# Performance work log

Hardware: AMD Instinct MI355X
Metric: run time of the kernel (lower is better)

Reference implementation:

```python
import math
import jax, jax.numpy as jnp
from jax import lax


D_MODEL = 2048
BATCH = 2
SEQ = 4096
DEPTH = 4

N_MIXERS = 4
HEAD_DIM = 128
N_SB_HEADS = D_MODEL // HEAD_DIM
N_FOX_HEADS = D_MODEL // HEAD_DIM
SWA_HEAD_DIM = 64
N_SWA_HEADS = D_MODEL // SWA_HEAD_DIM
N_SWA_KV_HEADS = N_SWA_HEADS // 8
WINDOW = 128
MLA_HEADS = D_MODEL // 128
Q_LORA = D_MODEL // 4
KV_LORA = D_MODEL // 8
QK_NOPE = 128
QK_ROPE = 64
V_HEAD = 128
ROPE_THETA = 10000.0
MEM_LEN = 256
MEM_HEADS = 4
MEM_HEAD_DIM = 128
D_FF = ((8 * D_MODEL // 3 + 255) // 256) * 256
CONV_WIDTH = 3
NUM_BUCKETS = 32
MAX_DISTANCE = 128
Q_BLOCK = 128
EPS = 1e-6

SB_W = N_SB_HEADS * HEAD_DIM
FOX_W = N_FOX_HEADS * HEAD_DIM
SWA_W = N_SWA_HEADS * SWA_HEAD_DIM
SWA_KV_W = N_SWA_KV_HEADS * SWA_HEAD_DIM
MLA_W = MLA_HEADS * V_HEAD
MEM_W = MEM_HEADS * MEM_HEAD_DIM


def _n_uses(m):
    return (DEPTH - m + N_MIXERS - 1) // N_MIXERS


def _rmsnorm(x, g):
    x32 = x.astype(jnp.float32)
    y = x32 * lax.rsqrt(jnp.mean(x32 * x32, axis=-1, keepdims=True) + EPS)
    return y.astype(x.dtype) * g


def _to_blocks(a):
    B, H, S = a.shape[:3]
    a = a.reshape((B, H, S // Q_BLOCK, Q_BLOCK) + a.shape[3:])
    return jnp.moveaxis(a, 2, 0)


def _from_blocks(a):
    nb, B, H, qb = a.shape[:4]
    return jnp.moveaxis(a, 0, 2).reshape((B, H, nb * qb) + a.shape[4:])


def _stick_breaking_attention(q, k, v):
    S = q.shape[2]
    scale = q.shape[-1] ** -0.5
    kpos = jnp.arange(S)

    def block(xs):
        qb, i = xs
        qpos = i * Q_BLOCK + jnp.arange(Q_BLOCK)
        z = jnp.einsum('bhqd,bhkd->bhqk', qb, k).astype(jnp.float32) * scale
        strict = kpos[None, :] < qpos[:, None]
        log_keep = jnp.where(strict, jax.nn.log_sigmoid(-z), 0.0)
        log_after = lax.cumsum(log_keep, axis=3, reverse=True) - log_keep
        a = jnp.where(strict, jnp.exp(jax.nn.log_sigmoid(z) + log_after), 0.0)
        return jnp.einsum('bhqk,bhkd->bhqd', a.astype(v.dtype), v)

    out = lax.map(block, (_to_blocks(q), jnp.arange(S // Q_BLOCK)))
    return _from_blocks(out)


def _causal_softmax_attention(q, k, v, log_fcum=None):
    S = q.shape[2]
    scale = q.shape[-1] ** -0.5
    kpos = jnp.arange(S)
    nb = S // Q_BLOCK

    def block(xs):
        qb, i = xs[0], xs[1]
        qpos = i * Q_BLOCK + jnp.arange(Q_BLOCK)
        logits = jnp.einsum('bhqd,bhkd->bhqk', qb, k).astype(jnp.float32) * scale
        if log_fcum is not None:
            logits = logits + (xs[2][..., :, None] - log_fcum[:, :, None, :])
        logits = jnp.where(kpos[None, :] <= qpos[:, None], logits, -jnp.inf)
        p = jax.nn.softmax(logits, axis=-1)
        return jnp.einsum('bhqk,bhkd->bhqd', p.astype(v.dtype), v)

    if log_fcum is None:
        xs = (_to_blocks(q), jnp.arange(nb))
    else:
        xs = (_to_blocks(q), jnp.arange(nb), _to_blocks(log_fcum))
    return _from_blocks(lax.map(block, xs))


def _memory_attention(q_mem, mem_h, w_mem_kv):
    B, S, _ = q_mem.shape
    q = q_mem.reshape(B, S, MEM_HEADS, MEM_HEAD_DIM)
    kv = (mem_h @ w_mem_kv).reshape(B, mem_h.shape[1], 2, MEM_HEADS, MEM_HEAD_DIM)
    logits = jnp.einsum('bshd,bmhd->bhsm', q, kv[:, :, 0]).astype(jnp.float32) * MEM_HEAD_DIM ** -0.5
    p = jax.nn.softmax(logits, axis=-1)
    o = jnp.einsum('bhsm,bmhd->bshd', p.astype(q.dtype), kv[:, :, 1])
    return o.reshape(B, S, MEM_W)


def _heads(t, n, d):
    B, S, _ = t.shape
    return t.reshape(B, S, n, d).transpose(0, 2, 1, 3)


def _merge_heads(t):
    B, H, S, d = t.shape
    return t.transpose(0, 2, 1, 3).reshape(B, S, H * d)


def _sb_mixer(h, mem_h, w_in, w_mem_kv, w_out):
    q, k, v, q_mem = jnp.split(h @ w_in, [SB_W, 2 * SB_W, 3 * SB_W], axis=-1)
    o = _stick_breaking_attention(_heads(q, N_SB_HEADS, HEAD_DIM), _heads(k, N_SB_HEADS, HEAD_DIM),
                                  _heads(v, N_SB_HEADS, HEAD_DIM))
    o_mem = _memory_attention(q_mem, mem_h, w_mem_kv)
    return jnp.concatenate([_merge_heads(o), o_mem], axis=-1) @ w_out


def _fox_mixer(h, mem_h, w_in, b_f, w_mem_kv, w_out):
    q, k, v, f_logit, q_mem = jnp.split(
        h @ w_in, [FOX_W, 2 * FOX_W, 3 * FOX_W, 3 * FOX_W + N_FOX_HEADS], axis=-1)
    log_f = jax.nn.log_sigmoid((f_logit + b_f).astype(jnp.float32))
    log_fcum = jnp.cumsum(log_f, axis=1).transpose(0, 2, 1)
    o = _causal_softmax_attention(_heads(q, N_FOX_HEADS, HEAD_DIM), _heads(k, N_FOX_HEADS, HEAD_DIM),
                                  _heads(v, N_FOX_HEADS, HEAD_DIM), log_fcum)
    o_mem = _memory_attention(q_mem, mem_h, w_mem_kv)
    return jnp.concatenate([_merge_heads(o), o_mem], axis=-1) @ w_out


def _t5_bucket(dist):
    max_exact = NUM_BUCKETS // 2
    d = jnp.maximum(dist, 1).astype(jnp.float32)
    large = max_exact + (jnp.log(d / max_exact) / math.log(MAX_DISTANCE / max_exact)
                         * (NUM_BUCKETS - max_exact)).astype(jnp.int32)
    return jnp.where(dist < max_exact, dist, jnp.minimum(large, NUM_BUCKETS - 1))


def _swa_mixer(h, mem_h, rel_bias, w_in, sinks, w_mem_kv, w_out):
    B, S, _ = h.shape
    q, k, v, q_mem = jnp.split(h @ w_in, [SWA_W, SWA_W + SWA_KV_W, SWA_W + 2 * SWA_KV_W], axis=-1)
    nb = S // WINDOW
    G = N_SWA_HEADS // N_SWA_KV_HEADS
    qb = q.reshape(B, nb, WINDOW, N_SWA_KV_HEADS, G, SWA_HEAD_DIM)

    def window_keys(t):
        t = jnp.pad(t.reshape(B, S, N_SWA_KV_HEADS, SWA_HEAD_DIM), ((0, 0), (WINDOW, 0), (0, 0), (0, 0)))
        t = t.reshape(B, nb + 1, WINDOW, N_SWA_KV_HEADS, SWA_HEAD_DIM)
        return jnp.concatenate([t[:, :-1], t[:, 1:]], axis=2)

    kw, vw = window_keys(k), window_keys(v)
    logits = jnp.einsum('bnqhgd,bnkhd->bnhgqk', qb, kw).astype(jnp.float32) * SWA_HEAD_DIM ** -0.5
    qi = jnp.arange(WINDOW)[:, None]
    kj = jnp.arange(2 * WINDOW)[None, :]
    dist = WINDOW + qi - kj
    band = (dist >= 0) & (dist < WINDOW)
    real = (jnp.arange(nb)[:, None, None] * WINDOW + kj[None] - WINDOW) >= 0
    mask = band[None] & real
    bias = rel_bias[_t5_bucket(jnp.maximum(dist, 0))]
    bias = bias.transpose(2, 0, 1).reshape(N_SWA_KV_HEADS, G, WINDOW, 2 * WINDOW)
    logits = jnp.where(mask[None, :, None, None], logits + bias.astype(jnp.float32), -jnp.inf)
    sink = sinks.reshape(N_SWA_KV_HEADS, G)[None, None, :, :, None, None].astype(jnp.float32)
    m = jnp.maximum(jnp.max(logits, axis=-1, keepdims=True), sink)
    p = jnp.exp(logits - m)
    w = p / (jnp.sum(p, axis=-1, keepdims=True) + jnp.exp(sink - m))
    o = jnp.einsum('bnhgqk,bnkhd->bnqhgd', w.astype(vw.dtype), vw).reshape(B, S, SWA_W)
    o_mem = _memory_attention(q_mem, mem_h, w_mem_kv)
    return jnp.concatenate([o, o_mem], axis=-1) @ w_out


def _rope(x, positions):
    half = x.shape[-1] // 2
    inv_freq = ROPE_THETA ** (-jnp.arange(half, dtype=jnp.float32) / half)
    ang = positions.astype(jnp.float32)[:, :, None, None] * inv_freq
    cos, sin = jnp.cos(ang).astype(x.dtype), jnp.sin(ang).astype(x.dtype)
    x1, x2 = x[..., :half], x[..., half:]
    return jnp.concatenate([x1 * cos - x2 * sin, x2 * cos + x1 * sin], axis=-1)


def _mla_mixer(h, mem_h, positions, w_in, q_norm, w_uq, kv_norm, w_ukv, w_mem_kv, w_out):
    B, S, _ = h.shape
    c_q, c_kv, k_rope, q_mem = jnp.split(
        h @ w_in, [Q_LORA, Q_LORA + KV_LORA, Q_LORA + KV_LORA + QK_ROPE], axis=-1)
    q = (_rmsnorm(c_q, q_norm) @ w_uq).reshape(B, S, MLA_HEADS, QK_NOPE + QK_ROPE)
    kv = (_rmsnorm(c_kv, kv_norm) @ w_ukv).reshape(B, S, MLA_HEADS, QK_NOPE + V_HEAD)
    q_nope, q_pe = jnp.split(q, [QK_NOPE], axis=-1)
    k_nope, v = jnp.split(kv, [QK_NOPE], axis=-1)
    q_pe = _rope(q_pe, positions)
    k_pe = _rope(k_rope[:, :, None, :], positions)
    q = jnp.concatenate([q_nope, q_pe], axis=-1)
    k = jnp.concatenate([k_nope, jnp.broadcast_to(k_pe, (B, S, MLA_HEADS, QK_ROPE))], axis=-1)
    o = _causal_softmax_attention(q.transpose(0, 2, 1, 3), k.transpose(0, 2, 1, 3), v.transpose(0, 2, 1, 3))
    o_mem = _memory_attention(q_mem, mem_h, w_mem_kv)
    return jnp.concatenate([_merge_heads(o), o_mem], axis=-1) @ w_out


def _conv_ffn(h, w_up, conv_w, conv_b, w_down):
    S = h.shape[1]
    u = h @ w_up
    up = jnp.pad(u, ((0, 0), (CONV_WIDTH - 1, 0), (0, 0)))
    c = conv_b
    for tap in range(CONV_WIDTH):
        c = c + conv_w[tap] * up[:, tap:tap + S]
    gate, val = jnp.split(c, [D_FF], axis=-1)
    return (jax.nn.silu(gate) * val) @ w_down


def setup_inputs(seed: int = 0) -> dict:
    key = jax.random.key(seed)
    ks = iter(jax.random.split(key, 32))
    f32 = jnp.float32

    def w(shape, fan_in):
        return jax.random.normal(next(ks), shape, f32) * fan_in ** -0.5

    def gain(shape):
        return 1.0 + 0.05 * jax.random.normal(next(ks), shape, f32)

    na, nb, nc, nd = _n_uses(0), _n_uses(1), _n_uses(2), _n_uses(3)
    x = jax.random.normal(next(ks), (BATCH, SEQ, D_MODEL), f32)
    mem = jax.random.normal(next(ks), (BATCH, MEM_LEN, D_MODEL), f32)
    positions = (jax.random.randint(next(ks), (BATCH, 1), 0, 1024, dtype=jnp.int32)
                 + jnp.arange(SEQ, dtype=jnp.int32)[None, :])
    rel_bias = 0.5 * jax.random.normal(next(ks), (NUM_BUCKETS, N_SWA_HEADS), f32)
    attn_norm = gain((DEPTH, D_MODEL))
    mem_norm = gain((DEPTH, D_MODEL))
    w_mem_kv = w((DEPTH, D_MODEL, 2 * MEM_W), D_MODEL)
    ffn_norm = gain((DEPTH, D_MODEL))
    ffn_w_up = w((DEPTH, D_MODEL, 2 * D_FF), D_MODEL)
    ffn_conv_w = w((DEPTH, CONV_WIDTH, 2 * D_FF), CONV_WIDTH)
    ffn_conv_b = 0.02 * jax.random.normal(next(ks), (DEPTH, 2 * D_FF), f32)
    ffn_w_down = w((DEPTH, D_FF, D_MODEL), D_FF)
    final_norm = gain((D_MODEL,))
    sb_w_in = w((na, D_MODEL, 3 * SB_W + MEM_W), D_MODEL)
    sb_w_out = w((na, SB_W + MEM_W, D_MODEL), SB_W + MEM_W)
# ... rest of the reference not shown
```

## Files before the change

### kernel.hip

```cpp
#include <hip/hip_runtime.h>
#include <hip/hip_cooperative_groups.h>
#include <cstdio>
#include <cstdint>
namespace cg = cooperative_groups;

#ifndef N_LAUNCH_MODE
#define N_LAUNCH_MODE 1
#endif

#ifndef RESCALE_ALWAYS
#define RESCALE_ALWAYS 1
#endif
#ifndef PROBE_GEMM_REPS
#define PROBE_GEMM_REPS 1
#endif
#ifndef PROBE_SYNC_EXTRA
#define PROBE_SYNC_EXTRA 0
#endif
#ifndef PROBE_ATT_REPS
#define PROBE_ATT_REPS 1
#endif
#define LAS __attribute__((address_space(3)))
typedef unsigned short bf16_t;
typedef short bf16x8 __attribute__((ext_vector_type(8)));
// ... 94 lines not shown
__device__ __forceinline__ XcdBarrier xcd_barrier_post(unsigned* bar, volatile LAS unsigned* st) {
    XcdBarrier b; b.bar = bar; b.x = xb_xcc_id(); b.st = st;
    if (threadIdx.x == 0) (void)xb_add(&bar[XB_XCNT(b.x)], 1u);
    return b;
}
__device__ __forceinline__ void xcd_barrier_complete(unsigned* bar, unsigned x, unsigned& nloc, unsigned& nx) {
    const unsigned G = gridDim.x * gridDim.y * gridDim.z;
    unsigned sum, cnt, mine, sp = 0u;
    for (;;) {
        sum = 0u; cnt = 0u; mine = 0u;
#pragma unroll
        for (unsigned j = 0; j < 16; ++j) { const unsigned c = xb_ld(&bar[XB_XCNT(j)]); sum += c; cnt += (c > 0u) ? 1u : 0u; mine = (j == x) ? c : mine; }
        if (sum == G) break;
        __builtin_amdgcn_s_sleep(1);
        if ((++sp & 255u) == 0u) { if (xb_ld(&bar[XB_TMO])) break; if (sp > XB_SPIN_CAP) { atomicAdd(&bar[XB_TMO], 1u); break; } }
    }
    nloc = mine > 0u ? mine : 1u; nx = cnt > 0u ? cnt : 1u;
}
__device__ __forceinline__ void xcd_barrier(const XcdBarrier& b) {
    asm volatile("s_waitcnt vmcnt(0)" ::: "memory");
    __syncthreads();
    if (threadIdx.x == 0) {
        unsigned* bar = b.bar;
        __builtin_amdgcn_s_waitcnt(0);
        unsigned nloc = b.st[0], nx = b.st[1];
        if (nloc == 0u) { xcd_barrier_complete(bar, b.x, nloc, nx); b.st[0] = nloc; b.st[1] = nx; }
        const unsigned old = xb_add(&bar[XB_XSUB(b.x)], 1u);
        const unsigned gen = old / nloc;
        if (old + 1u == (gen + 1u) * nloc) {
            __builtin_amdgcn_fence(__ATOMIC_RELEASE, "agent");
            asm volatile("s_waitcnt vmcnt(0)" ::: "memory");
            const unsigned og = xb_add(&bar[XB_TOP], 1u);
            const unsigned tg = og / nx;
            if (og + 1u == (tg + 1u) * nx) xb_add(&bar[XB_TOPGEN], 1u);
            else XB_SPIN(xb_ld(&bar[XB_TOPGEN]) == tg, bar);
            __builtin_amdgcn_fence(__ATOMIC_ACQUIRE, "agent");
            xb_add(&bar[XB_XGEN(b.x)], 1u);
            asm volatile("s_waitcnt vmcnt(0)" ::: "memory");
        } else {
            XB_SPIN(xb_ld(&bar[XB_XGEN(b.x)]) == gen, bar);
            __builtin_amdgcn_fence(__ATOMIC_ACQUIRE, "agent");
            asm volatile("s_waitcnt vmcnt(0)" ::: "memory");
        }
    }
    __syncthreads();
}

namespace pg8 {
constexpr int BM = 256, BK = 64, HALF = 128, HTB = HALF * BK * 2, STAGE_BYTES = 8 * HTB, NXCD = 8, WGM = 8;
__device__ __forceinline__ int lds_byte(int r, int c) { const int st = (r >> 4) * 2 + (c >> 5), rr = r & 15, cc = c & 31, ob = rr * 64 + cc * 2; return st * 1024 + (ob ^ (((ob >> 9) & 1) << 5)); }
__device__ __forceinline__ void stage_rc(int b, int& R, int& C) { const int st = b / 1024, sb = b % 1024, swz = sb ^ (((sb >> 9) & 1) << 5); R = (st >> 1) * 16 + swz / 64; C = (st & 1) * 32 + (swz % 64) / 2; }
__device__ __forceinline__ int perm32(int rho) { const int n = rho >> 4, i = rho & 15; return 8 * (i >> 2) + 4 * n + (i & 3); }
struct Unit { int pm, pn, which; };
struct Gemm { const bf16_t* A; const bf16_t* Bt; int M, N, K; const bf16_t* A2; const bf16_t* Bt2; };

struct Order {
    int nM, nN, nwg, G, c, diag, nM2, nN2, nwg2;
    __device__ void init(int M, int N, int G_, int c_, int diag_, int M2 = 0, int N2 = 0) { nM = M / BM; nN = N / BM; nwg = nM * nN; G = G_; c = c_; diag = diag_; nM2 = M2 / BM; nN2 = N2 / BM; nwg2 = nM2 * nN2; }
    static __device__ void tile_map(int wgid, int nM_, int nN_, int nwg_, Unit& u) {
        { const int q = nwg_ / NXCD, r = nwg_ % NXCD, xcd = wgid % NXCD, off = wgid / NXCD; wgid = (xcd < r ? xcd * (q + 1) : r * (q + 1) + (xcd - r) * q) + off; }
        const int nig = WGM * nN_, gid = wgid / nig, fm = gid * WGM, gsz = (nM_ - fm) < WGM ? (nM_ - fm) : WGM;
        u.pm = fm + ((wgid % nig) % gsz); u.pn = (wgid % nig) / gsz;
    }
    __device__ bool next(int i, Unit& u) const {
        u.which = 0;
        if (diag) { const int L = i * G + c; if (L >= 16) return false; const int l = L >> 2; u.pm = 2 * l + (L & 1); u.pn = 2 * l + ((L >> 1) & 1); return true; }
        const long L = (long)i * G + c; if (L >= nwg + nwg2) return false;
        if (L < nwg) tile_map((int)L, nM, nN, nwg, u); else { u.which = 1; tile_map((int)L - nwg, nM2, nN2, nwg2, u); }
        return true;
    }
};

struct Epi {
    int kind, smode; bf16_t* O; float* X; bf16_t* XB; float* ssq; int ldc; LAS unsigned char* lds;
    bf16_t* O2; int ldc2, smode2;
    const float* cw; const float* cb; bf16_t* G; bf16_t* US;
    __device__ __forceinline__ float row_rs(int row, int fq) const {
        const f32x4 a = *(const f32x4*)(ssq + (size_t)row * 32 + fq * 8), b = *(const f32x4*)(ssq + (size_t)row * 32 + fq * 8 + 4);
        float t = ((a[0] + a[1]) + (a[2] + a[3])) + ((b[0] + b[1]) + (b[2] + b[3]));
        t += __shfl_xor(t, 16); t += __shfl_xor(t, 32);
        return rsqrtf(t * (1.f / 2048.f) + 1e-6f);
    }
    static __device__ __forceinline__ unsigned ror1(unsigned x) { return (unsigned)__builtin_amdgcn_update_dpp(0, (int)x, 0x121, 0xf, 0xf, false); }
    static __device__ __forceinline__ unsigned ror2(unsigned x) { return (unsigned)__builtin_amdgcn_update_dpp(0, (int)x, 0x122, 0xf, 0xf, false); }
    __device__ __forceinline__ void ffn_gate(const f32x4 (&acc)[2][2][4][2], const Unit& u, int wr, int wc, int fr, int fq) const {
        unsigned row0 = (unsigned)(u.pm * BM + wr * 64 + fr), ch0 = (unsigned)(u.pn * HALF + wc * 32 + 8 * fq);
        asm volatile("" : "+v"(row0), "+v"(ch0));
        u32x2 pk[2][2][4][2];
#pragma unroll
        for (int h = 0; h < 2; ++h) {
            f32x4 pa[4], pb[4];
#pragma unroll
            for (int i = 0; i < 4; ++i) { const unsigned qo = (row0 + h * HALF + i * 16) * 32u + fq * 8u; pa[i] = *(const f32x4*)(ssq + qo); pb[i] = *(const f32x4*)(ssq + qo + 4u); }
#pragma unroll
            for (int i = 0; i < 4; ++i) { float t = ((pa[i][0] + pa[i][1]) + (pa[i][2] + pa[i][3])) + ((pb[i][0] + pb[i][1]) + (pb[i][2] + pb[i][3]));
                t += __shfl_xor(t, 16); t += __shfl_xor(t, 32); const float rsr = rsqrtf(t * (1.f / 2048.f) + 1e-6f);
#pragma unroll
                for (int bj = 0; bj < 2; ++bj)
#pragma unroll
                    for (int n = 0; n < 2; ++n) { const f32x4 v = acc[h][bj][i][n] * rsr; pk[h][bj][i][n].x = cvt_pk_bf16(v[0], v[1]); pk[h][bj][i][n].y = cvt_pk_bf16(v[2], v[3]); } }
            __builtin_amdgcn_sched_barrier(0);
        }
#pragma unroll
        for (int n = 0; n < 2; ++n) {
            __builtin_amdgcn_sched_barrier(0);
            const unsigned ch = ch0 + 4u * n;
            const f32x4 wg0 = *(const f32x4*)(cw + ch), wg1 = *(const f32x4*)(cw + (11264u + ch)), wg2 = *(const f32x4*)(cw + (22528u + ch)), bg = *(const f32x4*)(cb + ch);
            const f32x4 wv0 = *(const f32x4*)(cw + (5632u + ch)), wv1 = *(const f32x4*)(cw + (16896u + ch)), wv2 = *(const f32x4*)(cw + (28160u + ch)), bv = *(const f32x4*)(cb + (5632u + ch));
#pragma unroll
            for (int ai = 0; ai < 2; ++ai) {
                u32x2 gp = (u32x2){0u, 0u}, vp = gp;
#pragma unroll
                for (int m = 0; m < 4; ++m) {
                    const unsigned row = row0 + ai * HALF + m * 16;
                    const u32x2 gc = pk[ai][0][m][n], vc = pk[ai][1][m][n];
                    u32x2 g1, g2, v1, v2;
#pragma unroll
                    for (int q = 0; q < 2; ++q) {
                        const unsigned a1 = ror1(gc[q]), b1 = ror1(gp[q]), a2 = ror2(gc[q]), b2 = ror2(gp[q]);
                        const unsigned c1 = ror1(vc[q]), d1 = ror1(vp[q]), c2 = ror2(vc[q]), d2 = ror2(vp[q]);
                        g1[q] = fr >= 1 ? a1 : b1; g2[q] = fr >= 2 ? a2 : b2; v1[q] = fr >= 1 ? c1 : d1; v2[q] = fr >= 2 ? c2 : d2;
                    }
                    float o[4];
#pragma unroll
                    for (int j = 0; j < 4; ++j) {
                        const int q = j >> 1; const bool hi = j & 1;
                        const float g0f = hi ? bf_hi(gc[q]) : bf_lo(gc[q]), g1f = hi ? bf_hi(g1[q]) : bf_lo(g1[q]), g2f = hi ? bf_hi(g2[q]) : bf_lo(g2[q]);
                        const float v0f = hi ? bf_hi(vc[q]) : bf_lo(vc[q]), v1f = hi ? bf_hi(v1[q]) : bf_lo(v1[q]), v2f = hi ? bf_hi(v2[q]) : bf_lo(v2[q]);
                        const float cg = bg[j] + wg0[j] * g2f + wg1[j] * g1f + wg2[j] * g0f;
                        const float cv = bv[j] + wv0[j] * v2f + wv1[j] * v1f + wv2[j] * v0f;
                        o[j] = __fdividef(cg, 1.f + __expf(-cg)) * cv;
                    }
                    { u32x2 w; w.x = cvt_pk_bf16(o[0], o[1]); w.y = cvt_pk_bf16(o[2], o[3]); *(u32x2*)(G + (row * 5632u + ch)) = w; }
                    if ((m == 0 && fr < 2) || (m == 3 && fr >= 14)) {
                        const unsigned slot = (m == 0) ? (unsigned)fr : (unsigned)(fr - 12), uo = ((row >> 6) * 4u + slot) * 11264u + ch;
                        *(u32x2*)(US + uo) = gc; *(u32x2*)(US + (uo + 5632u)) = vc;
                    }
                    gp = gc; vp = vc;
                    __builtin_amdgcn_sched_barrier(0);
                }
            }
        }
    }
    template <int KIND> __device__ __forceinline__ void init_acc(f32x4 (&acc)[2][2][4][2], const Unit& u, int wr, int wc, int fr, int fq) const {
        const int row0 = u.pm * BM + wr * 64 + fr, col0 = u.pn * BM + wc * 32 + 8 * fq;
#pragma unroll
        for (int ai = 0; ai < 2; ++ai)
#pragma unroll
            for (int bj = 0; bj < 2; ++bj)
#pragma unroll
                for (int m = 0; m < 4; ++m)
#pragma unroll
                    for (int n = 0; n < 2; ++n) {
                        if (KIND == 1) acc[ai][bj][m][n] = *(const f32x4*)(X + (size_t)(row0 + ai * HALF + m * 16) * ldc + col0 + bj * HALF + 4 * n);
                        else acc[ai][bj][m][n] = (f32x4){0.f, 0.f, 0.f, 0.f};
                    }
    }
    template <int KIND> __device__ __forceinline__ void run(const f32x4 (&acc)[2][2][4][2], const Unit& u, int wr, int wc, int fr, int fq) const {
        const int row0 = u.pm * BM + wr * 64 + fr, col0 = u.pn * BM + wc * 32 + 8 * fq;
        if (KIND == 2) { ffn_gate(acc, u, wr, wc, fr, fq); return; }
        if (KIND == 0) {
            const int sm = u.which ? smode2 : smode, ld = u.which ? ldc2 : ldc; bf16_t* Oo = u.which ? O2 : O;
            LAS float* wsc = (LAS float*)(lds + 131072) + (wr * 4 + wc) * 64;
            if (sm == 2) {
                const int i = fq * 16 + fr, tok = u.pn * BM + wc * 32 + (i & 31) + (i >> 5) * HALF;
                float t = 0.f;
#pragma unroll
                for (int j = 0; j < 8; ++j) { const f32x4 a = *(const f32x4*)(ssq + (size_t)tok * 32 + 4 * j); t += (a[0] + a[1]) + (a[2] + a[3]); }
                wsc[i] = rsqrtf(t * (1.f / 2048.f) + 1e-6f);
                asm volatile("s_waitcnt lgkmcnt(0)" ::: "memory");
            }
            float rs8[8];
            if (sm == 1) {
                f32x4 pa[8], pb[8];
#pragma unroll
                for (int i = 0; i < 8; ++i) { const float* q = ssq + (size_t)(row0 + (i >> 2) * HALF + (i & 3) * 16) * 32 + fq * 8; pa[i] = *(const f32x4*)q; pb[i] = *(const f32x4*)(q + 4); }
#pragma unroll
                for (int i = 0; i < 8; ++i) { float t = ((pa[i][0] + pa[i][1]) + (pa[i][2] + pa[i][3])) + ((pb[i][0] + pb[i][1]) + (pb[i][2] + pb[i][3]));
                    t += __shfl_xor(t, 16); t += __shfl_xor(t, 32); rs8[i] = rsqrtf(t * (1.f / 2048.f) + 1e-6f); }
            } else {
#pragma unroll
                for (int i = 0; i < 8; ++i) rs8[i] = 1.f;
            }
#pragma unroll
            for (int ai = 0; ai < 2; ++ai)
#pragma unroll
                for (int m = 0; m < 4; ++m) { const int row = row0 + ai * HALF + m * 16; bf16_t* rowp = Oo + (size_t)row * ld + col0;
                    const float rsr = rs8[ai * 4 + m];
#pragma unroll
                    for (int bj = 0; bj < 2; ++bj) { f32x4 v0 = acc[ai][bj][m][0] * rsr, v1 = acc[ai][bj][m][1] * rsr;
                        if (sm == 2) { const f32x4 q0 = *(const LAS f32x4*)(wsc + bj * 32 + 8 * fq), q1 = *(const LAS f32x4*)(wsc + bj * 32 + 8 * fq + 4); v0 = v0 * q0; v1 = v1 * q1; }
                        u32x4 w; w.x = cvt_pk_bf16(v0[0], v0[1]); w.y = cvt_pk_bf16(v0[2], v0[3]); w.z = cvt_pk_bf16(v1[0], v1[1]); w.w = cvt_pk_bf16(v1[2], v1[3]);
                        *(u32x4*)(rowp + bj * HALF) = w; } }
            if (sm == 2) asm volatile("s_waitcnt lgkmcnt(0)" ::: "memory");
        } else {
#pragma unroll
            for (int ai = 0; ai < 2; ++ai)
#pragma unroll
                for (int m = 0; m < 4; ++m) { const int row = row0 + ai * HALF + m * 16; float* rowp = X + (size_t)row * ldc + col0; bf16_t* bp = XB + (size_t)row * ldc + col0;
                    float ss = 0.f;
#pragma unroll
                    for (int bj = 0; bj < 2; ++bj) {
                        f32x4* p0 = (f32x4*)(rowp + bj * HALF); f32x4* p1 = (f32x4*)(rowp + bj * HALF + 4);
                        const f32x4 v0 = acc[ai][bj][m][0], v1 = acc[ai][bj][m][1];
                        *p0 = v0; *p1 = v1;
                        ss += (v0[0] * v0[0] + v0[1] * v0[1]) + (v0[2] * v0[2] + v0[3] * v0[3]) + (v1[0] * v1[0] + v1[1] * v1[1]) + (v1[2] * v1[2] + v1[3] * v1[3]);
                        u32x4 w; w.x = cvt_pk_bf16(v0[0], v0[1]); w.y = cvt_pk_bf16(v0[2], v0[3]); w.z = cvt_pk_bf16(v1[0], v1[1]); w.w = cvt_pk_bf16(v1[2], v1[3]);
                        *(u32x4*)(bp + bj * HALF) = w;
                    }
                    ss += __shfl_xor(ss, 16); ss += __shfl_xor(ss, 32);
                    if (fq == 0) ssq[(size_t)row * 32 + u.pn * 4 + wc] = ss;
                }
        }
    }
};

template <int KIND> __device__ __forceinline__ void gemm_phase(LAS unsigned char* lds, const Gemm g, const Order& S, const Epi& E) {
    const int tid = otid(), wid = __builtin_amdgcn_readfirstlane(tid >> 6), lane = tid & 63, wr = wid >> 2, wc = wid & 3, fr = lane & 15, fq = lane >> 4;
    const int K = g.K, nt = K / BK;
    unsigned voffA[2], voffB[2];
#pragma unroll
    for (int i = 0; i < 2; ++i) { int R, C; stage_rc(tid * 16 + i * 8192, R, C); const int Rb = (R & ~31) + perm32(R & 31);
        voffA[i] = (unsigned)(R * K + C) * 2u; voffB[i] = (unsigned)(Rb * K + C) * 2u; }
    const size_t kstep = (size_t)(BK * 2);
    const size_t hstep = (size_t)HALF * K * 2;
    const size_t tstep = 2 * hstep;
    const unsigned ldsw = (unsigned)wid * 1024u;
    const int aoff = lds_byte(wr * 64 + fr, fq * 8), boff = lds_byte(wc * 32 + fr, fq * 8);
#define PG8_SA(b, h) (((b) * 2 + (h)) * HTB)
#define PG8_SB(b, h) ((4 + (b) * 2 + (h)) * HTB)
#define PG8_STAGE(bufoff, gbase, voff) do { _Pragma("unroll") for (int _i = 0; _i < 2; ++_i) \
        __builtin_amdgcn_global_load_lds((const unsigned*)((const char*)(gbase) + (voff)[_i]), (LAS unsigned*)(lds + (bufoff) + ldsw + _i * 8192), 16, 0, 0); } while (0)
#define PG8_LDA(dst, b, h) do { _Pragma("unroll") for (int m = 0; m < 4; ++m) _Pragma("unroll") for (int k = 0; k < 2; ++k) dst[m][k] = *(const LAS bf16x8*)(lds + PG8_SA(b, h) + aoff + m * 2048 + k * 1024); } while (0)
#define PG8_LDB(dst, b, h) do { _Pragma("unroll") for (int n = 0; n < 2; ++n) _Pragma("unroll") for (int k = 0; k < 2; ++k) dst[n][k] = *(const LAS bf16x8*)(lds + PG8_SB(b, h) + boff + n * 2048 + k * 1024); } while (0)
#define PG8_MMA(ai, bj, At, Bt) do { __builtin_amdgcn_s_setprio(1); _Pragma("unroll") for (int m = 0; m < 4; ++m) _Pragma("unroll") for (int n = 0; n < 2; ++n) _Pragma("unroll") for (int k = 0; k < 2; ++k) \
        acc[ai][bj][m][n] = __builtin_amdgcn_mfma_f32_16x16x32_bf16(Bt[n][k], At[m][k], acc[ai][bj][m][n], 0, 0, 0); __builtin_amdgcn_s_setprio(0); } while (0)
#define PG8_WAIT_V(n) asm volatile("s_waitcnt vmcnt(" #n ")" ::: "memory")
#define PG8_WAIT_L(n) asm volatile("s_waitcnt lgkmcnt(" #n ")" ::: "memory")
#define PG8_BAR __builtin_amdgcn_s_barrier()
#define PG8_SCHED __builtin_amdgcn_sched_barrier(0)
    Unit cur, nxt; int ui = 0;
    if (!S.next(0, cur)) return;
    f32x4 acc[2][2][4][2];
    E.template init_acc<KIND>(acc, cur, wr, wc, fr, fq);
    bf16x8 At[4][2], B0[2][2], B1[2][2];
    const char* cA = (const char*)(cur.which ? g.A2 : g.A) + (size_t)cur.pm * tstep; const char* cB = (const char*)(cur.which ? g.Bt2 : g.Bt) + (size_t)cur.pn * tstep;
    PG8_STAGE(PG8_SB(0, 0), cB, voffB); PG8_STAGE(PG8_SA(0, 0), cA, voffA); PG8_STAGE(PG8_SB(0, 1), cB + hstep, voffB); PG8_STAGE(PG8_SA(0, 1), cA + hstep, voffA);
    if (wr == 1) PG8_BAR;
    PG8_WAIT_V(4); PG8_BAR;
    PG8_STAGE(PG8_SB(1, 0), cB + kstep, voffB); PG8_STAGE(PG8_SA(1, 0), cA + kstep, voffA); PG8_STAGE(PG8_SB(1, 1), cB + hstep + kstep, voffB);
    PG8_WAIT_V(6); PG8_BAR;
    for (;;) {
        const bool has_next = S.next(ui + 1, nxt);
        const char* nA = has_next ? (const char*)(nxt.which ? g.A2 : g.A) + (size_t)nxt.pm * tstep : cA; const char* nB = has_next ? (const char*)(nxt.which ? g.Bt2 : g.Bt) + (size_t)nxt.pn * tstep : cB;
        for (int t = 0; t < nt; t += 2) {
            const bool last = (t == nt - 2);
            const char* a1 = cA + (size_t)(t + 1) * kstep;
            const char* a2 = last ? nA : cA + (size_t)(t + 2) * kstep; const char* b2 = last ? nB : cB + (size_t)(t + 2) * kstep;
            const char* a3 = a2 + kstep; const char* b3 = b2 + kstep;
            PG8_LDB(B0, 0, 0); PG8_SCHED; PG8_LDA(At, 0, 0); PG8_STAGE(PG8_SA(1, 1), a1 + hstep, voffA);
            PG8_WAIT_L(8); PG8_BAR; PG8_WAIT_L(0); PG8_MMA(0, 0, At, B0); PG8_BAR; PG8_SCHED;
            PG8_LDB(B1, 0, 1); PG8_STAGE(PG8_SB(0, 0), b2, voffB);
            PG8_BAR; PG8_WAIT_L(0); PG8_MMA(0, 1, At, B1); PG8_BAR;
            PG8_LDA(At, 0, 1); PG8_STAGE(PG8_SA(0, 0), a2, voffA);
            PG8_BAR; PG8_WAIT_L(0); PG8_MMA(1, 0, At, B0); PG8_BAR; PG8_SCHED;
            PG8_STAGE(PG8_SB(0, 1), b2 + hstep, voffB);
            PG8_WAIT_V(6); PG8_BAR; PG8_MMA(1, 1, At, B1); PG8_BAR;
            PG8_LDB(B0, 1, 0); PG8_SCHED; PG8_LDA(At, 1, 0); PG8_STAGE(PG8_SA(0, 1), a2 + hstep, voffA);
            PG8_WAIT_L(8); PG8_BAR; PG8_WAIT_L(0); PG8_MMA(0, 0, At, B0); PG8_BAR; PG8_SCHED;
            PG8_LDB(B1, 1, 1); PG8_STAGE(PG8_SB(1, 0), b3, voffB);
            PG8_BAR; PG8_WAIT_L(0); PG8_MMA(0, 1, At, B1); PG8_BAR;
            PG8_LDA(At, 1, 1); PG8_STAGE(PG8_SA(1, 0), a3, voffA);
            PG8_BAR; PG8_WAIT_L(0); PG8_MMA(1, 0, At, B0); PG8_BAR; PG8_SCHED;
            PG8_STAGE(PG8_SB(1, 1), b3 + hstep, voffB);
            PG8_WAIT_V(6); PG8_BAR; PG8_MMA(1, 1, At, B1); PG8_BAR;
        }
        E.template run<KIND>(acc, cur, wr, wc, fr, fq);
        if (!has_next) break;
        E.template init_acc<KIND>(acc, nxt, wr, wc, fr, fq);
        cur = nxt; cA = nA; cB = nB; ++ui;
    }
    PG8_WAIT_V(0);
    if (wr == 0) PG8_BAR;
    PG8_BAR;
#undef PG8_SA
#undef PG8_SB
#undef PG8_STAGE
#undef PG8_LDA
#undef PG8_LDB
#undef PG8_MMA
#undef PG8_WAIT_V
#undef PG8_WAIT_L
#undef PG8_BAR
#undef PG8_SCHED
}
}

struct GemmDesc { const bf16_t* A; const bf16_t* Bt; int M, N, K; int kind; bf16_t* O; float* X; int ldc; int diag; int smode; };

struct Seg { const float* src; bf16_t* dst; const float* gain; int K, ldw, c0, ncols, rep, cstride, dstride, nitems; };
constexpr int NSEG = 37;

__device__ __forceinline__ void set_seg(LAS Seg* s, const float* src, bf16_t* dst, int K, int ldw, int c0, int ncols, int rep = 1, int cstride = 0, int dstride = 0, const float* gain = nullptr) {
    { int z = 0; asm volatile("" : "+v"(z)); K += z; ldw += z; c0 += z; ncols += z; rep += z; cstride += z; dstride += z; }
    { unsigned long long u0 = (unsigned long long)src, u1 = (unsigned long long)dst, u2 = (unsigned long long)gain; asm volatile("" : "+v"(u0), "+v"(u1), "+v"(u2));
      src = (const float*)u0; dst = (bf16_t*)u1; gain = (const float*)u2; }
    s->src = src; s->dst = dst; s->gain = gain; s->K = K; s->ldw = ldw; s->c0 = c0; s->ncols = ncols; s->rep = rep; s->cstride = cstride; s->dstride = dstride; s->nitems = (K / 64) * (ncols / 64) * rep;
}
__device__ void build_segs(const Params& p, LAS Seg* sg) {
    unsigned char* ws = p.ws; int n = 0;
    for (int i = 0; i < 4; ++i) {
        set_seg(sg + n++, p.in[I_WUP] + (size_t)i * 2048 * 11264, (bf16_t*)(ws + W_UP) + (size_t)i * 11264 * 2048, 2048, 11264, 0, 128, 44, 128, 256, p.in[I_FFN_NORM] + i * 2048);
        set_seg(sg + n++, p.in[I_WUP] + (size_t)i * 2048 * 11264, (bf16_t*)(ws + W_UP) + (size_t)i * 11264 * 2048 + (size_t)128 * 2048, 2048, 11264, 5632, 128, 44, 128, 256, p.in[I_FFN_NORM] + i * 2048);
        set_seg(sg + n++, p.in[I_WDOWN] + (size_t)i * 5632 * 2048, (bf16_t*)(ws + W_DOWN) + (size_t)i * 2048 * 5632, 5632, 2048, 0, 2048);
    }
    set_seg(sg + n++, p.in[I_SB_IN], (bf16_t*)(ws + W_SB_IN1), 2048, 6656, 0, 4096, 1, 0, 0, p.in[I_ATTN_NORM] + 0 * 2048);
    set_seg(sg + n++, p.in[I_SB_IN], (bf16_t*)(ws + W_SB_IN1) + (size_t)4096 * 2048, 2048, 6656, 6144, 512, 1, 0, 0, p.in[I_ATTN_NORM] + 0 * 2048);
    set_seg(sg + n++, p.in[I_SB_IN], (bf16_t*)(ws + W_SB_V), 2048, 6656, 4096, 2048, 1, 0, 0, p.in[I_ATTN_NORM] + 0 * 2048);
    set_seg(sg + n++, p.in[I_SB_OUT], (bf16_t*)(ws + W_SB_OUT), 2560, 2048, 0, 2048);
    set_seg(sg + n++, p.in[I_FOX_IN], (bf16_t*)(ws + W_FOX_IN1), 2048, 6672, 0, 4096, 1, 0, 0, p.in[I_ATTN_NORM] + 1 * 2048);
    set_seg(sg + n++, p.in[I_FOX_IN], (bf16_t*)(ws + W_FOX_IN1) + (size_t)4096 * 2048, 2048, 6672, 6160, 512, 1, 0, 0, p.in[I_ATTN_NORM] + 1 * 2048);
    set_seg(sg + n++, p.in[I_FOX_IN], (bf16_t*)(ws + W_FOX_V), 2048, 6672, 4096, 2048, 1, 0, 0, p.in[I_ATTN_NORM] + 1 * 2048);
    set_seg(sg + n++, p.in[I_FOX_OUT], (bf16_t*)(ws + W_FOX_OUT), 2560, 2048, 0, 2048);
    set_seg(sg + n++, p.in[I_SWA_IN], (bf16_t*)(ws + W_SWA_IN1), 2048, 3072, 0, 2304, 1, 0, 0, p.in[I_ATTN_NORM] + 2 * 2048);
    set_seg(sg + n++, p.in[I_SWA_IN], (bf16_t*)(ws + W_SWA_IN1) + (size_t)2304 * 2048, 2048, 3072, 2560, 512, 1, 0, 0, p.in[I_ATTN_NORM] + 2 * 2048);
    set_seg(sg + n++, p.in[I_SWA_IN], (bf16_t*)(ws + W_SWA_V), 2048, 3072, 2304, 256, 1, 0, 0, p.in[I_ATTN_NORM] + 2 * 2048);
    set_seg(sg + n++, p.in[I_SWA_OUT], (bf16_t*)(ws + W_SWA_OUT), 2560, 2048, 0, 2048);
    set_seg(sg + n++, p.in[I_MLA_IN], (bf16_t*)(ws + W_MLA_IN), 2048, 1344, 0, 1344, 1, 0, 0, p.in[I_ATTN_NORM] + 3 * 2048);
    set_seg(sg + n++, p.in[I_MLA_UQ], (bf16_t*)(ws + W_MLA_UQ), 512, 3072, 0, 3072);
    set_seg(sg + n++, p.in[I_MLA_UKV], (bf16_t*)(ws + W_MLA_KN), 256, 4096, 0, 128, 16, 256, 128);
    set_seg(sg + n++, p.in[I_MLA_UKV], (bf16_t*)(ws + W_MLA_V), 256, 4096, 128, 128, 16, 256, 128);
    set_seg(sg + n++, p.in[I_MLA_OUT], (bf16_t*)(ws + W_MLA_OUT), 2560, 2048, 0, 2048);
    for (int i = 0; i < 4; ++i) {
        set_seg(sg + n++, p.in[I_WMEMKV] + (size_t)i * 2048 * 1024, (bf16_t*)(ws + W_MEMK) + (size_t)i * 512 * 2048, 2048, 1024, 0, 512);
        set_seg(sg + n++, p.in[I_WMEMKV] + (size_t)i * 2048 * 1024, (bf16_t*)(ws + W_MEMV) + (size_t)i * 512 * 2048, 2048, 1024, 512, 512);
    }
}

__device__ __forceinline__ void transpose_item(const float* W, int ldw, int K, int c0, bf16_t* WT, int item, int nblk, LAS float* scr, int lane, const float* gain, bool nt) {
    const int kb = item / nblk, nb = item % nblk, k0 = 64 * kb, n0 = 64 * nb;
    const float* src = W + (size_t)(k0 + (lane >> 4)) * ldw + c0 + n0 + (lane & 15) * 4;
    f32x4 v[16];
#pragma unroll
    for (int j = 0; j < 16; ++j) v[j] = __builtin_nontemporal_load((const f32x4*)(src + (size_t)(4 * j) * ldw));
    if (gain) {
#pragma unroll
        for (int j = 0; j < 16; ++j) v[j] = v[j] * gain[k0 + 4 * j + (lane >> 4)];
    }
#pragma unroll
    for (int j = 0; j < 16; ++j) { LAS float* d = scr + (4 * j + (lane >> 4)) * 65 + (lane & 15) * 4; d[0] = v[j].x; d[1] = v[j].y; d[2] = v[j].z; d[3] = v[j].w; }
    asm volatile("s_waitcnt lgkmcnt(0)" ::: "memory");
    const int c = lane & 7;
#pragma unroll
    for (int j = 0; j < 8; ++j) { const int n = (lane >> 3) + 8 * j; const LAS float* sp = scr + (8 * c) * 65 + n;
        u32x4 o; o.x = cvt_pk_bf16(sp[0 * 65], sp[1 * 65]); o.y = cvt_pk_bf16(sp[2 * 65], sp[3 * 65]); o.z = cvt_pk_bf16(sp[4 * 65], sp[5 * 65]); o.w = cvt_pk_bf16(sp[6 * 65], sp[7 * 65]);
        u32x4* dp = (u32x4*)(WT + (size_t)(n0 + n) * K + k0 + 8 * c);
        if (nt) __builtin_nontemporal_store(o, dp); else *dp = o; }
    asm volatile("s_waitcnt lgkmcnt(0)" ::: "memory");
}

__device__ __forceinline__ void rms_row_bf16(const float* xrow, const float* g, bf16_t* orow, float* xcopy, int lane, f32x4 (&y)[8]) {
    const f32x4* xr = (const f32x4*)xrow + lane; float ss = 0.f;
#pragma unroll
    for (int j = 0; j < 8; ++j) { y[j] = xr[64 * j]; ss += (y[j].x * y[j].x + y[j].y * y[j].y) + (y[j].z * y[j].z + y[j].w * y[j].w); }
    if (xcopy) {
#pragma unroll
        for (int j = 0; j < 8; ++j) ((f32x4*)xcopy + lane)[64 * j] = y[j];
    }
    const float rs = rsqrtf(wave_sum(ss) * (1.f / 2048.f) + 1e-6f);
    const f32x4* gr = (const f32x4*)g + lane; u32x2* o8 = (u32x2*)orow + lane;
#pragma unroll
    for (int j = 0; j < 8; ++j) { const f32x4 gg = gr[64 * j]; y[j] = (y[j] * rs) * gg; u32x2 w; w.x = cvt_pk_bf16(y[j].x, y[j].y); w.y = cvt_pk_bf16(y[j].z, y[j].w); o8[64 * j] = w; }
}

__device__ void phase_conv(const Params& p, LAS unsigned char* lds) {
    LAS Seg* sg = (LAS Seg*)lds;
    const int tid = otid(), wave = tid >> 6, lane = tid & 63;
    if (tid == 0) build_segs(p, sg);
    __syncthreads();
    LAS float* scr = (LAS float*)(lds + 4096 + wave * 16640);
    const int gw = blockIdx.x * NWAVE + wave, NGW = gridDim.x * NWAVE;
    int total = 0;
    for (int s = 0; s < NSEG; ++s) total += sg[s].nitems;
    for (int it = gw; it < total; it += NGW) {
        int r = it, s = 0;
        while (r >= sg[s].nitems) { r -= sg[s].nitems; ++s; }
        const int K = sg[s].K, nblk = sg[s].ncols / 64, per = (K / 64) * nblk, ri = r / per, within = r - ri * per;
        const size_t doff = (size_t)((const unsigned char*)sg[s].dst - p.ws);
        const bool keep = (doff >= W_SB_IN1 && doff < W_FOX_IN1) || (doff >= W_MEMK && doff < W_UP + (size_t)11264 * 2048 * 2) || (doff >= W_DOWN && doff < W_DOWN + (size_t)2048 * 5632 * 2);
        transpose_item(sg[s].src, sg[s].ldw, K, sg[s].c0 + ri * sg[s].cstride, sg[s].dst + (size_t)ri * sg[s].dstride * K, within, nblk, scr, lane, sg[s].gain, !keep);
    }
    for (int rt = gw; rt < 2048; rt += NGW) {
        const int l = rt >> 9, r = rt & 511; f32x4 y[8];
        rms_row_bf16(p.in[I_MEM] + (size_t)r * 2048, p.in[I_MEM_NORM] + l * 2048, (bf16_t*)(p.ws + OFF_MEMH) + (size_t)rt * 2048, nullptr, lane, y);
    }
    const int gt = blockIdx.x * NTHR + tid, NT = gridDim.x * NTHR;
    for (int i = gt; i < 32 * 128; i += NT) {
        const int h = i >> 7, dist = i & 127; int bucket;
        if (dist < 16) bucket = dist;
        else { const float d = (float)dist; int large = 16 + (int)(logf(d / 16.f) / 2.0794415416798357f * 16.f); bucket = large < 31 ? large : 31; }
        ((float*)(p.ws + OFF_BIAST))[i] = p.in[I_RELB][bucket * 32 + h];
    }
    for (int i = gt; i < 16 * 2048; i += NT) { const int j = i >> 11, k = i & 2047; ((float*)(p.ws + OFF_WF))[i] = p.in[I_FOX_IN][(size_t)k * 6672 + 6144 + j]; }
    for (int i = gt; i < 192 * 2048 / 8; i += NT) ((u32x4*)((bf16_t*)(p.ws + W_MLA_IN) + (size_t)1344 * 2048))[i] = (u32x4){0u, 0u, 0u, 0u};
}

__device__ void phase_norm(const Params& p, const float* xin, const float* g, int mode) {
    const int tid = otid(), wave = tid >> 6, lane = tid & 63;
    const int gw = blockIdx.x * NWAVE + wave, NGW = gridDim.x * NWAVE;
    for (int row = gw; row < T; row += NGW) {
        const f32x4* xr = (const f32x4*)(xin + (size_t)row * 2048) + lane; f32x4 y[8]; float ss = 0.f;
#pragma unroll
        for (int j = 0; j < 8; ++j) { y[j] = xr[64 * j]; ss += (y[j].x * y[j].x + y[j].y * y[j].y) + (y[j].z * y[j].z + y[j].w * y[j].w); }
        ss = wave_sum(ss);
        if (mode == 1) {
            f32x4* xc = (f32x4*)((float*)(p.ws + OFF_XR) + (size_t)row * 2048) + lane; u32x2* o8 = (u32x2*)((bf16_t*)(p.ws + OFF_H) + (size_t)row * 2048) + lane;
#pragma unroll
            for (int j = 0; j < 8; ++j) { xc[64 * j] = y[j]; u32x2 w; w.x = cvt_pk_bf16(y[j].x, y[j].y); w.y = cvt_pk_bf16(y[j].z, y[j].w); o8[64 * j] = w; }
            if (lane < 32) ((float*)(p.ws + OFF_SSQ))[(size_t)row * 32 + lane] = lane == 0 ? ss : 0.f;
            continue;
        }
        const float rs = rsqrtf(ss * (1.f / 2048.f) + 1e-6f);
        const f32x4* gr = (const f32x4*)g + lane;
        if (mode == 3) {
            f32x4* o = (f32x4*)(p.out + (size_t)row * 2048) + lane;
#pragma unroll
            for (int j = 0; j < 8; ++j) o[64 * j] = (y[j] * rs) * gr[64 * j];
            continue;
        }
#pragma unroll
        for (int j = 0; j < 8; ++j) y[j] = (y[j] * rs) * gr[64 * j];
        const float* wf = (const float*)(p.ws + OFF_WF);
        float mine = 0.f;
#pragma unroll 1
        for (int jf = 0; jf < 16; ++jf) {
            const f32x4* wr_ = (const f32x4*)(wf + jf * 2048) + lane; float d = 0.f;
#pragma unroll
            for (int j = 0; j < 8; ++j) { const f32x4 w = wr_[64 * j]; d += (y[j].x * w.x + y[j].y * w.y) + (y[j].z * w.z + y[j].w * w.w); }
            d = wave_sum(d);
            if (lane == jf) mine = d;
        }
        if (lane < 16) { const float xv = mine + p.in[I_FOX_BF][lane]; const float ls = fminf(xv, 0.f) - __logf(1.f + __expf(-fabsf(xv))); ((float*)(p.ws + OFF_LF))[(size_t)row * 16 + lane] = ls; }
    }
}

__device__ void fox_scan(const Params& p, LAS unsigned char* lds) {
    LAS float* sh = (LAS float*)lds; const int tid = otid();
    for (int bh = blockIdx.x; bh < 32; bh += gridDim.x) {
        const int bb = bh >> 4, head = bh & 15; const float* lf = (const float*)(p.ws + OFF_LF); float* lfc = (float*)(p.ws + OFF_LFC) + (size_t)bh * 4096;
        float v[8]; float run = 0.f;
#pragma unroll
        for (int e = 0; e < 8; ++e) { run += lf[(size_t)(bb * 4096 + tid * 8 + e) * 16 + head]; v[e] = run; }
        sh[tid] = run; __syncthreads();
        for (int off = 1; off < 512; off <<= 1) { float x = sh[tid]; if (tid >= off) x += sh[tid - off]; __syncthreads(); sh[tid] = x; __syncthreads(); }
        const float excl = sh[tid] - run;
#pragma unroll
        for (int e = 0; e < 8; ++e) lfc[tid * 8 + e] = excl + v[e];
        __syncthreads();
    }
}

__device__ void ffn_fixup(const Params& p, int layer, int pm) {
    const bf16_t* us = (const bf16_t*)(p.ws + OFF_U); bf16_t* g = (bf16_t*)(p.ws + OFF_G);
    const float* cw = p.in[I_CONVW] + (size_t)layer * 3 * 11264; const float* cb = p.in[I_CONVB] + (size_t)layer * 11264;
    constexpr int NCH = DFF / 8;
    for (int item = otid(); item < 8 * NCH; item += NTHR) {
        const int ri = item / NCH, chunk = item - ri * NCH, c = chunk * 8, w = ri & 1, t = pm * 256 + (ri >> 1) * 64 + w, blk = t >> 6, tl = t & (SEQ - 1);
        const bf16_t* r0 = us + ((size_t)blk * 4 + w) * 11264 + c;
        const bf16_t* r1 = w == 1 ? us + ((size_t)blk * 4 + 0) * 11264 + c : us + ((size_t)(blk - 1) * 4 + 3) * 11264 + c;
        const bf16_t* r2 = w == 1 ? us + ((size_t)(blk - 1) * 4 + 3) * 11264 + c : us + ((size_t)(blk - 1) * 4 + 2) * 11264 + c;
        const bool has1 = tl >= 1, has2 = tl >= 2;
        const u32x4 z4 = (u32x4){0u, 0u, 0u, 0u};
        const u32x4 a0 = *(const u32x4*)r0, b0 = *(const u32x4*)(r0 + DFF);
        const u32x4 a1 = has1 ? *(const u32x4*)r1 : z4, b1 = has1 ? *(const u32x4*)(r1 + DFF) : z4;
        const u32x4 a2 = has2 ? *(const u32x4*)r2 : z4, b2 = has2 ? *(const u32x4*)(r2 + DFF) : z4;
        float o[8];
#pragma unroll
        for (int e = 0; e < 8; ++e) {
            const int q = e >> 1; const bool hi = e & 1;
            const float g0 = hi ? bf_hi(a0[q]) : bf_lo(a0[q]), g1 = hi ? bf_hi(a1[q]) : bf_lo(a1[q]), g2 = hi ? bf_hi(a2[q]) : bf_lo(a2[q]);
            const float v0 = hi ? bf_hi(b0[q]) : bf_lo(b0[q]), v1 = hi ? bf_hi(b1[q]) : bf_lo(b1[q]), v2 = hi ? bf_hi(b2[q]) : bf_lo(b2[q]);
            const float cg = cb[c + e] + cw[c + e] * g2 + cw[11264 + c + e] * g1 + cw[22528 + c + e] * g0;
            const float cv = cb[DFF + c + e] + cw[DFF + c + e] * v2 + cw[11264 + DFF + c + e] * v1 + cw[22528 + DFF + c + e] * v0;
            o[e] = cg / (1.f + __expf(-cg)) * cv;
        }
        u32x4 wv; wv.x = cvt_pk_bf16(o[0], o[1]); wv.y = cvt_pk_bf16(o[2], o[3]); wv.z = cvt_pk_bf16(o[4], o[5]); wv.w = cvt_pk_bf16(o[6], o[7]);
        *(u32x4*)(g + (size_t)t * DFF + c) = wv;
    }
}

__device__ void phase_mla_mid(const Params& p) {
    const int tid = otid(), wave = tid >> 6, lane = tid & 63;
    const int gw = blockIdx.x * NWAVE + wave, NGW = gridDim.x * NWAVE;
    const bf16_t* pr = (const bf16_t*)(p.ws + OFF_PROJ);
    for (int row = gw; row < T; row += NGW) {
        const bf16_t* rp = pr + (size_t)row * 1536;
        { const u32x4 a = *(const u32x4*)(rp + lane * 8); float v[8];
#pragma unroll
          for (int e = 0; e < 4; ++e) { v[2 * e] = bf_lo(a[e]); v[2 * e + 1] = bf_hi(a[e]); }
          float ss = 0.f;
#pragma unroll
          for (int e = 0; e < 8; ++e) ss += v[e] * v[e];
          const float rs = rsqrtf(wave_sum(ss) * (1.f / 512.f) + 1e-6f);
          const f32x4 g0 = *(const f32x4*)(p.in[I_MLA_QN] + lane * 8), g1 = *(const f32x4*)(p.in[I_MLA_QN] + lane * 8 + 4);
          u32x4 w; w.x = cvt_pk_bf16(v[0] * rs * g0[0], v[1] * rs * g0[1]); w.y = cvt_pk_bf16(v[2] * rs * g0[2], v[3] * rs * g0[3]);
          w.z = cvt_pk_bf16(v[4] * rs * g1[0], v[5] * rs * g1[1]); w.w = cvt_pk_bf16(v[6] * rs * g1[2], v[7] * rs * g1[3]);
          *(u32x4*)((bf16_t*)(p.ws + OFF_CQN) + (size_t)row * 512 + lane * 8) = w; }
        { const u32x2 a = *(const u32x2*)(rp + 512 + lane * 4); float v[4] = {bf_lo(a.x), bf_hi(a.x), bf_lo(a.y), bf_hi(a.y)};
          const float ss = v[0] * v[0] + v[1] * v[1] + v[2] * v[2] + v[3] * v[3];
          const float rs = rsqrtf(wave_sum(ss) * (1.f / 256.f) + 1e-6f);
          const f32x4 g0 = *(const f32x4*)(p.in[I_MLA_KVN] + lane * 4);
          u32x2 w; w.x = cvt_pk_bf16(v[0] * rs * g0[0], v[1] * rs * g0[1]); w.y = cvt_pk_bf16(v[2] * rs * g0[2], v[3] * rs * g0[3]);
          *(u32x2*)((bf16_t*)(p.ws + OFF_CKVN) + (size_t)row * 256 + lane * 4) = w; }
        if (lane < 32) {
            const float x1 = __uint_as_float((unsigned)rp[768 + lane] << 16), x2 = __uint_as_float((unsigned)rp[800 + lane] << 16);
            const float pos = (float)((const int*)p.in[I_POS])[row]; float s, c; sincos_big(pos * rope_inv_freq(lane), s, c);
            bf16_t* ko = (bf16_t*)(p.ws + OFF_KPE) + (size_t)row * 64;
            const unsigned w = cvt_pk_bf16(x1 * c - x2 * s, x2 * c + x1 * s);
            ko[lane] = (bf16_t)(w & 0xffffu); ko[32 + lane] = (bf16_t)(w >> 16);
        }
    }
}

struct AttnArgs {
    const bf16_t* q; int ldq, qoff;
    const bf16_t* k; int ldk, koff;
    const bf16_t* k2;
    const bf16_t* vt; int ldvt, vrow0, vcol_base;
    int qrow_base, krow_base;
    bf16_t* o; int ocol;
    int q0;
    const float* lfc; const float* biasrow; float sink; const int* pos;
    float scale;
};

#ifndef NQB_SB
#define NQB_SB 2
#endif
#ifndef NQB_FOX
#define NQB_FOX 2
#endif
#ifndef NQB_SWA
#define NQB_SWA 2
#endif
#ifndef NQB_MLA
#define NQB_MLA 2
#endif
#ifndef NQB_MEM
#define NQB_MEM 1
#endif
template <int MODE, int NQB, int NNB, bool MASKED>
__device__ __forceinline__ void att_scores(f32x4 (&st)[4][NQB], f32x4 (&oacc)[NNB][NQB], float (&mrun)[NQB], float (&lsum)[NQB], float (&carry)[NQB], const float (&ct)[NQB],
                                           int wr0, int r, int quad, int kt, float scale2, LAS unsigned char* tbl) {
    const int key0 = kt * 64 + quad * 4;
#pragma unroll
    for (int qb = 0; qb < NQB; ++qb) {
        const int t = wr0 + qb * 16 + r;
        if (MODE == 0) {
            float gprod[4];
#pragma unroll
            for (int kb = 0; kb < 4; ++kb) {
                float pe = 1.f;
#pragma unroll
                for (int j = 3; j >= 0; --j) {
                    const float u = __builtin_amdgcn_fmed3f(st[kb][qb][j] * scale2, -115.f, 115.f);
                    const float e = fast_exp2(u);
                    float beta = __builtin_amdgcn_rcpf(1.f + e), omb = e * beta;
                    if (MASKED) { const bool valid = (key0 + kb * 16 + j) < t; beta = valid ? beta : 0.f; omb = valid ? omb : 1.f; }
                    st[kb][qb][j] = beta * pe;
                    pe *= omb;
                }
// ... 391 lines not shown
```

Baseline: 4.963 ms.

## Store residual stream as bf16 hi/lo pair instead of fp32

The fp32 residual stream is replaced by two bf16 arrays: a high part, which is the existing bf16 copy used as the GEMM operand, and a low-order correction. The residual GEMM epilogue now writes only the correction, and the accumulator init and norm phases rebuild the fp32 value by adding the two parts. This removes the separate fp32 write and read of the residual, saving memory traffic. In exchange it adds conversion ALU work and gives about 16 mantissa bits instead of fp32 precision.

```diff
diff --git a/kernel.hip b/kernel.hip
--- a/kernel.hip
+++ b/kernel.hip
@@ -270,8 +270,11 @@
                 for (int m = 0; m < 4; ++m)
 #pragma unroll
                     for (int n = 0; n < 2; ++n) {
-                        if (KIND == 1) acc[ai][bj][m][n] = *(const f32x4*)(X + (size_t)(row0 + ai * HALF + m * 16) * ldc + col0 + bj * HALF + 4 * n);
-                        else acc[ai][bj][m][n] = (f32x4){0.f, 0.f, 0.f, 0.f};
+                        if (KIND == 1) {
+                            const size_t eo = (size_t)(row0 + ai * HALF + m * 16) * ldc + col0 + bj * HALF + 4 * n;
+                            const u32x2 hi = *(const u32x2*)(XB + eo), lo = *(const u32x2*)((const bf16_t*)X + eo);
+                            acc[ai][bj][m][n] = (f32x4){bf_lo(hi.x) + bf_lo(lo.x), bf_hi(hi.x) + bf_hi(lo.x), bf_lo(hi.y) + bf_lo(lo.y), bf_hi(hi.y) + bf_hi(lo.y)};
+                        } else acc[ai][bj][m][n] = (f32x4){0.f, 0.f, 0.f, 0.f};
                     }
     }
     template <int KIND> __device__ __forceinline__ void run(const f32x4 (&acc)[2][2][4][2], const Unit& u, int wr, int wc, int fr, int fq) const {
@@ -315,16 +318,16 @@
 #pragma unroll
             for (int ai = 0; ai < 2; ++ai)
 #pragma unroll
-                for (int m = 0; m < 4; ++m) { const int row = row0 + ai * HALF + m * 16; float* rowp = X + (size_t)row * ldc + col0; bf16_t* bp = XB + (size_t)row * ldc + col0;
+                for (int m = 0; m < 4; ++m) { const int row = row0 + ai * HALF + m * 16; bf16_t* lp = (bf16_t*)X + (size_t)row * ldc + col0; bf16_t* bp = XB + (size_t)row * ldc + col0;
                     float ss = 0.f;
 #pragma unroll
                     for (int bj = 0; bj < 2; ++bj) {
-                        f32x4* p0 = (f32x4*)(rowp + bj * HALF); f32x4* p1 = (f32x4*)(rowp + bj * HALF + 4);
                         const f32x4 v0 = acc[ai][bj][m][0], v1 = acc[ai][bj][m][1];
-                        *p0 = v0; *p1 = v1;
                         ss += (v0[0] * v0[0] + v0[1] * v0[1]) + (v0[2] * v0[2] + v0[3] * v0[3]) + (v1[0] * v1[0] + v1[1] * v1[1]) + (v1[2] * v1[2] + v1[3] * v1[3]);
                         u32x4 w; w.x = cvt_pk_bf16(v0[0], v0[1]); w.y = cvt_pk_bf16(v0[2], v0[3]); w.z = cvt_pk_bf16(v1[0], v1[1]); w.w = cvt_pk_bf16(v1[2], v1[3]);
-                        *(u32x4*)(bp + bj * HALF) = w;
+                        u32x4 wl; wl.x = cvt_pk_bf16(v0[0] - bf_lo(w.x), v0[1] - bf_hi(w.x)); wl.y = cvt_pk_bf16(v0[2] - bf_lo(w.y), v0[3] - bf_hi(w.y));
+                        wl.z = cvt_pk_bf16(v1[0] - bf_lo(w.z), v1[1] - bf_hi(w.z)); wl.w = cvt_pk_bf16(v1[2] - bf_lo(w.w), v1[3] - bf_hi(w.w));
+                        *(u32x4*)(bp + bj * HALF) = w; *(u32x4*)(lp + bj * HALF) = wl;
                     }
                     ss += __shfl_xor(ss, 16); ss += __shfl_xor(ss, 32);
                     if (fq == 0) ssq[(size_t)row * 32 + u.pn * 4 + wc] = ss;
@@ -527,14 +530,23 @@
     const int tid = otid(), wave = tid >> 6, lane = tid & 63;
     const int gw = blockIdx.x * NWAVE + wave, NGW = gridDim.x * NWAVE;
     for (int row = gw; row < T; row += NGW) {
-        const f32x4* xr = (const f32x4*)(xin + (size_t)row * 2048) + lane; f32x4 y[8]; float ss = 0.f;
-#pragma unroll
-        for (int j = 0; j < 8; ++j) { y[j] = xr[64 * j]; ss += (y[j].x * y[j].x + y[j].y * y[j].y) + (y[j].z * y[j].z + y[j].w * y[j].w); }
+        f32x4 y[8]; float ss = 0.f;
+        u32x2* h8 = (u32x2*)((bf16_t*)(p.ws + OFF_H) + (size_t)row * 2048) + lane; u32x2* l8 = (u32x2*)((bf16_t*)(p.ws + OFF_XR) + (size_t)row * 2048) + lane;
+        if (mode == 1) {
+            const f32x4* xr = (const f32x4*)(xin + (size_t)row * 2048) + lane;
+#pragma unroll
+            for (int j = 0; j < 8; ++j) y[j] = xr[64 * j];
+        } else {
+#pragma unroll
+            for (int j = 0; j < 8; ++j) { const u32x2 a = h8[64 * j], b = l8[64 * j]; y[j] = (f32x4){bf_lo(a.x) + bf_lo(b.x), bf_hi(a.x) + bf_hi(b.x), bf_lo(a.y) + bf_lo(b.y), bf_hi(a.y) + bf_hi(b.y)}; }
+        }
+#pragma unroll
+        for (int j = 0; j < 8; ++j) ss += (y[j].x * y[j].x + y[j].y * y[j].y) + (y[j].z * y[j].z + y[j].w * y[j].w);
         ss = wave_sum(ss);
         if (mode == 1) {
-            f32x4* xc = (f32x4*)((float*)(p.ws + OFF_XR) + (size_t)row * 2048) + lane; u32x2* o8 = (u32x2*)((bf16_t*)(p.ws + OFF_H) + (size_t)row * 2048) + lane;
-#pragma unroll
-            for (int j = 0; j < 8; ++j) { xc[64 * j] = y[j]; u32x2 w; w.x = cvt_pk_bf16(y[j].x, y[j].y); w.y = cvt_pk_bf16(y[j].z, y[j].w); o8[64 * j] = w; }
+#pragma unroll
+            for (int j = 0; j < 8; ++j) { u32x2 w; w.x = cvt_pk_bf16(y[j].x, y[j].y); w.y = cvt_pk_bf16(y[j].z, y[j].w); h8[64 * j] = w;
+                u32x2 wl; wl.x = cvt_pk_bf16(y[j].x - bf_lo(w.x), y[j].y - bf_hi(w.x)); wl.y = cvt_pk_bf16(y[j].z - bf_lo(w.y), y[j].w - bf_hi(w.y)); l8[64 * j] = wl; }
             if (lane < 32) ((float*)(p.ws + OFF_SSQ))[(size_t)row * 32 + lane] = lane == 0 ? ss : 0.f;
             continue;
         }
```

Measured after the change: 4.928 ms. About the same (-0.7%).
